# Kernel tuning notes

Measured on AMD Instinct MI355X. Metric: run time of the kernel, lower is better.

Reference implementation:

```python
"""One layer of a chunk-causal hybrid streaming-encoder trunk.

Layer (sandwich RMSNorm + adaLN shift/scale/gate from a per-sequence condition c):
  h = x + 0.5 * g1 * postRMS(SwiGLU_1(mod1(preRMS(x))))          # macaron half-FFN #1
  h = h + g2 * postRMS(Mixer(mod2(preRMS(h))))                    # parallel token mixers
  h = h + 0.5 * g3 * postRMS(SwiGLU_2(mod3(preRMS(h))))          # macaron half-FFN #2
Mixer: one combined input projection -> [stick-breaking q,k,v | differential q1q2,k1k2,v | gate_A | gate_B];
  branch A = stick-breaking attention (8 heads, strictly per-frame causal, no positions);
  branch B = differential attention (4 heads, two softmax maps, learned lambda, ALiBi, chunk-causal mask);
  each branch projected to D_MODEL, merged by per-channel sigmoid gates, then one output projection.
Inputs: x (BATCH, SEQ, D_MODEL) f32, c (BATCH, D_MODEL) f32, per-layer weights stacked on a DEPTH axis.
Output: (BATCH, SEQ, D_MODEL).
"""
import math
import jax, jax.numpy as jnp
from jax import lax
import numpy as np

D_MODEL = 1024
BATCH = 8
SEQ = 8192
DEPTH = 1

CHUNK = 64
Q_BLOCK = 128
SB_HEADS = 8
SB_HEAD_DIM = 64
SB_WIDTH = SB_HEADS * SB_HEAD_DIM
DA_HEADS = 4
DA_HEAD_DIM = 64
DA_V_DIM = 2 * DA_HEAD_DIM
DA_QK_WIDTH = DA_HEADS * 2 * DA_HEAD_DIM
DA_V_WIDTH = DA_HEADS * DA_V_DIM
D_FF = 2816
N_SUB = 3
EPS = 1e-6
NEG = -1e30
IN_SIZES = (SB_WIDTH, SB_WIDTH, SB_WIDTH, DA_QK_WIDTH, DA_QK_WIDTH, DA_V_WIDTH, D_MODEL, D_MODEL)
IN_WIDTH = sum(IN_SIZES)
IN_SPLITS = tuple(int(v) for v in np.cumsum(IN_SIZES)[:-1])


def rms_norm(x, g):
    x32 = x.astype(jnp.float32)
    y = x32 * lax.rsqrt(jnp.mean(x32 * x32, axis=-1, keepdims=True) + EPS)
    return (y * g.astype(jnp.float32)).astype(x.dtype)


def swiglu(u, w_gate, w_up, w_down):
    return (jax.nn.silu(u @ w_gate) * (u @ w_up)) @ w_down


def to_blocks(t):
    b, h, s, d = t.shape
    return t.reshape(b, h, s // Q_BLOCK, Q_BLOCK, d).transpose(2, 0, 1, 3, 4)


def from_blocks(t):
    nb, b, h, qb, d = t.shape
    return t.transpose(1, 2, 0, 3, 4).reshape(b, h, nb * qb, d)


def stick_breaking_attention(q, k, v):
    """q,k,v: (B, H, S, d). A[t,s] = beta_ts * prod_{s<j<t}(1-beta_tj), s < t."""
    s_len = q.shape[2]
    scale = 1.0 / math.sqrt(q.shape[-1])
    spos = jnp.arange(s_len)
    tpos = spos.reshape(s_len // Q_BLOCK, Q_BLOCK)

    def block(args):
        qi, ti = args
        z = jnp.einsum('bhqd,bhkd->bhqk', qi, k).astype(jnp.float32) * scale
        before = spos[None, :] < ti[:, None]
        log_fail = jnp.where(before, jax.nn.log_sigmoid(-z), 0.0)
        later = lax.cumsum(log_fail, axis=3, reverse=True) - log_fail
        w = jnp.where(before, jnp.exp(jax.nn.log_sigmoid(z) + later), 0.0)
        return jnp.einsum('bhqk,bhkd->bhqd', w.astype(v.dtype), v)

    return from_blocks(lax.map(block, (to_blocks(q), tpos)))


def differential_attention(q1, q2, k1, k2, v, lam):
    """q*,k*: (B, H, S, d); v: (B, H, S, 2d). (softmax1 - lam*softmax2) V with ALiBi, chunk-causal."""
    s_len = q1.shape[2]
    n_heads = q1.shape[1]
    scale = 1.0 / math.sqrt(q1.shape[-1])
    slopes = jnp.asarray(2.0 ** (-8.0 * (np.arange(n_heads) + 1) / n_heads), dtype=jnp.float32)
    spos = jnp.arange(s_len)
    tpos = spos.reshape(s_len // Q_BLOCK, Q_BLOCK)

    def block(args):
        qi1, qi2, ti = args
        allowed = (spos[None, :] // CHUNK) <= (ti[:, None] // CHUNK)
        dist = jnp.abs(ti[:, None] - spos[None, :]).astype(jnp.float32)
        bias = -slopes[:, None, None] * dist
        s1 = jnp.einsum('bhqd,bhkd->bhqk', qi1, k1).astype(jnp.float32) * scale + bias
        s2 = jnp.einsum('bhqd,bhkd->bhqk', qi2, k2).astype(jnp.float32) * scale + bias
        p = (jax.nn.softmax(jnp.where(allowed, s1, NEG), axis=-1)
             - lam * jax.nn.softmax(jnp.where(allowed, s2, NEG), axis=-1))
        return jnp.einsum('bhqk,bhkd->bhqd', p.astype(v.dtype), v)

    return from_blocks(lax.map(block, (to_blocks(q1), to_blocks(q2), tpos)))


def token_mixer(u, w_in, lq1, lk1, lq2, lk2, subln, w_branch_sb, w_branch_da, w_out, lambda_init):
    b, s, _ = u.shape
    proj = u @ w_in
    qa, ka, va, qd, kd, vd, ga, gd = jnp.split(proj, IN_SPLITS, axis=-1)

    def heads(t, h):
        return t.reshape(b, s, h, -1).transpose(0, 2, 1, 3)

    ya = stick_breaking_attention(heads(qa, SB_HEADS), heads(ka, SB_HEADS), heads(va, SB_HEADS))
    ya = ya.transpose(0, 2, 1, 3).reshape(b, s, SB_WIDTH)

    qd = qd.reshape(b, s, DA_HEADS, 2, DA_HEAD_DIM).transpose(0, 2, 3, 1, 4)
    kd = kd.reshape(b, s, DA_HEADS, 2, DA_HEAD_DIM).transpose(0, 2, 3, 1, 4)
    f32 = jnp.float32
    lam = (jnp.exp(jnp.sum(lq1.astype(f32) * lk1.astype(f32)))
           - jnp.exp(jnp.sum(lq2.astype(f32) * lk2.astype(f32))) + lambda_init)
    yd = differential_attention(qd[:, :, 0], qd[:, :, 1], kd[:, :, 0], kd[:, :, 1],
                                heads(vd, DA_HEADS), lam)
    yd = rms_norm(yd, subln) * (1.0 - lambda_init)
    yd = yd.transpose(0, 2, 1, 3).reshape(b, s, DA_V_WIDTH)

    merged = jax.nn.sigmoid(ga) * (ya @ w_branch_sb) + jax.nn.sigmoid(gd) * (yd @ w_branch_da)
    return merged @ w_out


def setup_inputs(seed: int = 0) -> dict:
    key = jax.random.key(seed)
    ks = jax.random.split(key, 24)
    f32 = jnp.float32

    def dense(k, shape, fan_in):
        return jax.random.normal(k, shape, f32) * fan_in ** -0.5

    L, D, F = DEPTH, D_MODEL, D_FF
    return {
        "x": jax.random.normal(ks[0], (BATCH, SEQ, D), f32),
        "c": jax.random.normal(ks[1], (BATCH, D), f32),
        "w_ada": dense(ks[2], (L, D, N_SUB * 3 * D), D),
        "b_ada": 0.01 * jax.random.normal(ks[3], (L, N_SUB * 3 * D), f32),
        "norm_pre": 1.0 + 0.05 * jax.random.normal(ks[4], (L, N_SUB, D), f32),
        "norm_post": 1.0 + 0.05 * jax.random.normal(ks[5], (L, N_SUB, D), f32),
        "ffn1_w_gate": dense(ks[6], (L, D, F), D),
        "ffn1_w_up": dense(ks[7], (L, D, F), D),
        "ffn1_w_down": dense(ks[8], (L, F, D), F),
        "w_in": dense(ks[9], (L, D, IN_WIDTH), D),
        "da_lambda_q1": 0.1 * jax.random.normal(ks[10], (L, DA_HEAD_DIM), f32),
        "da_lambda_k1": 0.1 * jax.random.normal(ks[11], (L, DA_HEAD_DIM), f32),
        "da_lambda_q2": 0.1 * jax.random.normal(ks[12], (L, DA_HEAD_DIM), f32),
        "da_lambda_k2": 0.1 * jax.random.normal(ks[13], (L, DA_HEAD_DIM), f32),
        "da_subln": 1.0 + 0.05 * jax.random.normal(ks[14], (L, DA_V_DIM), f32),
        "w_branch_sb": dense(ks[15], (L, SB_WIDTH, D), SB_WIDTH),
        "w_branch_da": dense(ks[16], (L, DA_V_WIDTH, D), DA_V_WIDTH),
        "w_out": dense(ks[17], (L, D, D), D),
        "ffn2_w_gate": dense(ks[18], (L, D, F), D),
        "ffn2_w_up": dense(ks[19], (L, D, F), D),
        "ffn2_w_down": dense(ks[20], (L, F, D), F),
    }


def reference(x, c, w_ada, b_ada, norm_pre, norm_post, ffn1_w_gate, ffn1_w_up, ffn1_w_down,
              w_in, da_lambda_q1, da_lambda_k1, da_lambda_q2, da_lambda_k2, da_subln,
              w_branch_sb, w_branch_da, w_out, ffn2_w_gate, ffn2_w_up, ffn2_w_down):
    b = x.shape[0]
    h = x
    for l in range(DEPTH):
        lambda_init = 0.8 - 0.6 * math.exp(-0.3 * l)
        mod = (jax.nn.silu(c) @ w_ada[l] + b_ada[l]).reshape(b, N_SUB, 3, D_MODEL)

        def sublayer(h, i, fn, resid_w):
            shift = mod[:, i, 0, None, :]
            scale = mod[:, i, 1, None, :]
            gate = mod[:, i, 2, None, :]
            u = rms_norm(h, norm_pre[l, i]) * (1.0 + scale) + shift
            return h + resid_w * gate * rms_norm(fn(u), norm_post[l, i])

        h = sublayer(h, 0, lambda u: swiglu(u, ffn1_w_gate[l], ffn1_w_up[l], ffn1_w_down[l]), 0.5)
        h = sublayer(h, 1, lambda u: token_mixer(u, w_in[l], da_lambda_q1[l], da_lambda_k1[l],
                                                 da_lambda_q2[l], da_lambda_k2[l], da_subln[l],
                                                 w_branch_sb[l], w_branch_da[l], w_out[l],
                                                 lambda_init), 1.0)
        h = sublayer(h, 2, lambda u: swiglu(u, ffn2_w_gate[l], ffn2_w_up[l], ffn2_w_down[l]), 0.5)
    return h
```

## Files before the change

### kernel.hip

```cpp
#include <hip/hip_runtime.h>
#include <hip/hip_cooperative_groups.h>
#include <cstdio>
#include <cstdint>
namespace cg = cooperative_groups;

#define LAS __attribute__((address_space(3)))
typedef unsigned short bf16_t;
typedef short bf16x8 __attribute__((ext_vector_type(8)));
typedef short s16x4 __attribute__((ext_vector_type(4)));
typedef float f32x4 __attribute__((ext_vector_type(4)));
typedef float f32x16 __attribute__((ext_vector_type(16)));
typedef unsigned u32x4 __attribute__((ext_vector_type(4)));
typedef unsigned u32x2 __attribute__((ext_vector_type(2)));

constexpr int DM = 1024, NB = 8, SEQ = 8192, MT = NB * SEQ, DFF = 2816, NGU = 2 * DFF, INW = 5120, NMOD = 9216;
constexpr float EPS = 1e-6f, LOG2E = 1.4426950408889634f, LN2 = 0.6931471805599453f;
constexpr float LAMBDA_INIT = 0.2f;

constexpr size_t MiB = 1u << 20;
constexpr size_t WS_MODP = 1 * MiB;
constexpr size_t WS_SS = 6 * MiB;
constexpr size_t WS_WGU1 = 10 * MiB, WS_WD1 = 21 * MiB, WS_WIN = 27 * MiB, WS_WSB = 37 * MiB, WS_WDA = 38 * MiB, WS_WOUT = 39 * MiB, WS_WGU2 = 41 * MiB, WS_WD2 = 52 * MiB;
constexpr size_t WS_U = 64 * MiB;
constexpr size_t WS_Y = 192 * MiB;
// ... 127 lines not shown
#undef PG8_SCHED
}

struct EpiSwiGLU {
    bf16_t* H;
    __device__ __forceinline__ void operator()(const f32x4 (&acc)[2][2][4][2], const Unit& u, int wr, int wc, int fr, int fq) const {
        const int row0 = u.pm * BM + wr * 64 + fr, col0 = u.pn * HALF + wc * 32 + 8 * fq;
#pragma unroll
        for (int ai = 0; ai < 2; ++ai)
#pragma unroll
            for (int m = 0; m < 4; ++m) {
                float o[8];
#pragma unroll
                for (int n = 0; n < 2; ++n)
#pragma unroll
                    for (int e = 0; e < 4; ++e) { const float gv = acc[ai][0][m][n][e], uv = acc[ai][1][m][n][e]; o[n * 4 + e] = gv * sigmoidf_(gv) * uv; }
                u32x4 w; w.x = cvt_pk_bf16(o[0], o[1]); w.y = cvt_pk_bf16(o[2], o[3]); w.z = cvt_pk_bf16(o[4], o[5]); w.w = cvt_pk_bf16(o[6], o[7]);
                *(u32x4*)(H + (size_t)(row0 + ai * HALF + m * 16) * DFF + col0) = w;
                asm volatile("" ::: "memory");
            }
    }
};
struct EpiProj {
    bf16_t* P;
    __device__ __forceinline__ void operator()(const f32x4 (&acc)[2][2][4][2], const Unit& u, int wr, int wc, int fr, int fq) const {
        const int row0 = u.pm * BM + wr * 64 + fr, col0 = u.pn * BM + wc * 32 + 8 * fq; const bool sg = (u.pn * BM >= 3072);
#pragma unroll
        for (int ai = 0; ai < 2; ++ai)
#pragma unroll
            for (int m = 0; m < 4; ++m) { bf16_t* rowp = P + (size_t)(row0 + ai * HALF + m * 16) * INW + col0;
#pragma unroll
                for (int bj = 0; bj < 2; ++bj) { f32x4 v0 = acc[ai][bj][m][0], v1 = acc[ai][bj][m][1];
                    if (sg) {
#pragma unroll
                        for (int e = 0; e < 4; ++e) { v0[e] = sigmoidf_(v0[e]); v1[e] = sigmoidf_(v1[e]); } }
                    u32x4 w; w.x = cvt_pk_bf16(v0[0], v0[1]); w.y = cvt_pk_bf16(v0[2], v0[3]); w.z = cvt_pk_bf16(v1[0], v1[1]); w.w = cvt_pk_bf16(v1[2], v1[3]);
                    *(u32x4*)(rowp + bj * HALF) = w; }
                asm volatile("" ::: "memory"); }
    }
};
struct EpiY {
    bf16_t* Y; float* SS;
    __device__ __forceinline__ void operator()(const f32x4 (&acc)[2][2][4][2], const Unit& u, int wr, int wc, int fr, int fq) const {
        const int row0 = u.pm * BM + wr * 64 + fr, col0 = u.pn * BM + wc * 32 + 8 * fq;
#pragma unroll
        for (int ai = 0; ai < 2; ++ai)
#pragma unroll
            for (int m = 0; m < 4; ++m) { const int row = row0 + ai * HALF + m * 16; bf16_t* rowp = Y + (size_t)row * DM + col0; float s = 0.f;
#pragma unroll
                for (int bj = 0; bj < 2; ++bj) { const f32x4 v0 = acc[ai][bj][m][0], v1 = acc[ai][bj][m][1];
                    s += (v0[0] * v0[0] + v0[1] * v0[1]) + (v0[2] * v0[2] + v0[3] * v0[3]) + (v1[0] * v1[0] + v1[1] * v1[1]) + (v1[2] * v1[2] + v1[3] * v1[3]);
                    u32x4 w; w.x = cvt_pk_bf16(v0[0], v0[1]); w.y = cvt_pk_bf16(v0[2], v0[3]); w.z = cvt_pk_bf16(v1[0], v1[1]); w.w = cvt_pk_bf16(v1[2], v1[3]);
                    *(u32x4*)(rowp + bj * HALF) = w; }
                s += __shfl_xor(s, 16); s += __shfl_xor(s, 32);
                if (fq == 0) SS[(size_t)row * 16 + u.pn * 4 + wc] = s;
                asm volatile("" ::: "memory"); }
    }
};
template <bool FIRST> struct EpiGate {
    bf16_t* Mg; const bf16_t* P; int gcol;
    __device__ __forceinline__ void operator()(const f32x4 (&acc)[2][2][4][2], const Unit& u, int wr, int wc, int fr, int fq) const {
        const int row0 = u.pm * BM + wr * 64 + fr, col0 = u.pn * BM + wc * 32 + 8 * fq;
#pragma unroll
        for (int ai = 0; ai < 2; ++ai)
#pragma unroll
            for (int m = 0; m < 4; ++m) { const size_t row = (size_t)(row0 + ai * HALF + m * 16);
#pragma unroll
                for (int bj = 0; bj < 2; ++bj) { const f32x4 v0 = acc[ai][bj][m][0], v1 = acc[ai][bj][m][1];
                    const u32x4 sgv = *(const u32x4*)(P + row * INW + gcol + col0 + bj * HALF);
                    float o[8];
                    o[0] = bf_lo(sgv.x) * v0[0]; o[1] = bf_hi(sgv.x) * v0[1]; o[2] = bf_lo(sgv.y) * v0[2]; o[3] = bf_hi(sgv.y) * v0[3];
                    o[4] = bf_lo(sgv.z) * v1[0]; o[5] = bf_hi(sgv.z) * v1[1]; o[6] = bf_lo(sgv.w) * v1[2]; o[7] = bf_hi(sgv.w) * v1[3];
                    bf16_t* dst = Mg + row * DM + col0 + bj * HALF;
                    if (!FIRST) { const u32x4 t = *(const u32x4*)dst;
                        o[0] += bf_lo(t.x); o[1] += bf_hi(t.x); o[2] += bf_lo(t.y); o[3] += bf_hi(t.y); o[4] += bf_lo(t.z); o[5] += bf_hi(t.z); o[6] += bf_lo(t.w); o[7] += bf_hi(t.w); }
                    u32x4 w; w.x = cvt_pk_bf16(o[0], o[1]); w.y = cvt_pk_bf16(o[2], o[3]); w.z = cvt_pk_bf16(o[4], o[5]); w.w = cvt_pk_bf16(o[6], o[7]);
                    *(u32x4*)dst = w; asm volatile("" ::: "memory"); } }
    }
};
}

namespace att {
template <int MODE> struct C {
    static constexpr int NMAP = MODE ? 2 : 1, KW = 64 * NMAP, VD = 64 * NMAP, KP = KW * 2 + 16, VP = 136, KBUF = 64 * KP, VBUF = VD * VP;
    static constexpr int OFF_K = 0, OFF_V = 2 * KBUF, OFF_Q = 2 * KBUF + 2 * VBUF, QP = KW * 2 + 16, QBUF = 32 * QP, TOTAL = OFF_Q + 8 * QBUF;
    static constexpr int NKT = (64 * (KW / 8)) / 512;
};
__device__ __forceinline__ int crow(int r, int hi) { return (r & 3) + 8 * (r >> 2) + 4 * hi; }

template <int MODE>
__device__ __forceinline__ void attn_unit(LAS unsigned char* lds, bf16_t* P, int b, int h, int qb, float lam, const float* subln, float slope) {
    typedef C<MODE> CF;
    constexpr int NMAP = CF::NMAP, KW = CF::KW, VD = CF::VD, KP = CF::KP, VP = CF::VP, QP = CF::QP, NDB = VD / 32;
    int tid_ = threadIdx.x; asm volatile("" : "+v"(tid_));
    const int tid = tid_, lane = tid & 63, q = lane & 31, hi = lane >> 5; const int w = __builtin_amdgcn_readfirstlane(tid >> 6);
    const int qcol = MODE ? 1536 + 128 * h : 64 * h, kcol = MODE ? 2048 + 128 * h : 512 + 64 * h, vcol = MODE ? 2560 + 128 * h : 1024 + 64 * h;
    const size_t rowbase = (size_t)b * SEQ;
    LAS unsigned char* Qw = lds + CF::OFF_Q + w * CF::QBUF;
    {
        constexpr int CPR = KW / 8, NQ = 32 * CPR / 64;
        u32x4 qv[NQ];
#pragma unroll
        for (int i = 0; i < NQ; ++i) { const int cid = lane + 64 * i, r = cid / CPR, ch = cid % CPR;
            qv[i] = *(const u32x4*)(P + (rowbase + qb * 256 + w * 32 + r) * INW + qcol + 8 * ch); }
#pragma unroll
        for (int i = 0; i < NQ; ++i) { const int cid = lane + 64 * i, r = cid / CPR, ch = cid % CPR;
            *(LAS u32x4*)(Qw + r * QP + 16 * ch) = qv[i]; }
    }
    u32x4 kreg[CF::NKT], vreg[2];
    const bool vact = (MODE == 1) || (tid < 256);
    const int vkp = tid & 31, vc = tid >> 5;
    unsigned koff[CF::NKT];
#pragma unroll
    for (int i_ = 0; i_ < CF::NKT; ++i_) { const int tk_ = tid + 512 * i_, key_ = tk_ / (KW / 8), ch_ = tk_ % (KW / 8); koff[i_] = (unsigned)(key_ * INW + kcol + 8 * ch_) * 2u; }
    const unsigned voff0 = (unsigned)(2 * vkp * INW + vcol + 8 * vc) * 2u;
    const char* const Pb = (const char*)(P + rowbase * INW);
#define ATT_LOAD(kt) do { const char* tb_ = Pb + (size_t)(kt) * (64 * INW * 2); \
        _Pragma("unroll") for (int i_ = 0; i_ < CF::NKT; ++i_) kreg[i_] = *(const u32x4*)(tb_ + koff[i_]); \
        if (vact) { vreg[0] = *(const u32x4*)(tb_ + voff0); vreg[1] = *(const u32x4*)(tb_ + voff0 + INW * 2); } } while (0)
#define ATT_STORE(buf) do { LAS unsigned char* kb_ = lds + CF::OFF_K + (buf) * CF::KBUF; LAS unsigned char* vb_ = lds + CF::OFF_V + (buf) * CF::VBUF; \
        _Pragma("unroll") for (int i_ = 0; i_ < CF::NKT; ++i_) { const int tk_ = tid + 512 * i_, key_ = tk_ / (KW / 8), ch_ = tk_ % (KW / 8); \
            *(LAS u32x4*)(kb_ + key_ * KP + 16 * ch_) = kreg[i_]; } \
        if (vact) { _Pragma("unroll") for (int e_ = 0; e_ < 4; ++e_) { const unsigned a_ = vreg[0][e_], b_ = vreg[1][e_]; \
            *(LAS unsigned*)(vb_ + (8 * vc + 2 * e_) * VP + 4 * vkp) = (a_ & 0xffffu) | (b_ << 16); \
            *(LAS unsigned*)(vb_ + (8 * vc + 2 * e_ + 1) * VP + 4 * vkp) = (a_ >> 16) | (b_ & 0xffff0000u); } } } while (0)

    const int nt = 4 * (qb + 1);
    ATT_LOAD(nt - 1);
    ATT_STORE(0);
    f32x16 o1[NDB], o2[NDB];
#pragma unroll
    for (int d = 0; d < NDB; ++d) { o1[d] = (f32x16){}; o2[d] = (f32x16){}; }
    float m1 = -INFINITY, m2 = -INFINITY, l1 = 0.f, l2 = 0.f, carry = 0.f;
    const int tpos = qb * 256 + w * 32 + q;
    bool wdone = false;
    __syncthreads();
    for (int it = 0; it < nt; ++it) {
        const int kt = nt - 1 - it, cur = it & 1;
        const bool active = (kt - 4 * qb) <= (w >> 1);
        if (active && !wdone) {
            LAS unsigned char* Kb = lds + CF::OFF_K + cur * CF::KBUF; LAS unsigned char* Vb = lds + CF::OFF_V + cur * CF::VBUF;
#pragma unroll
// ... 42 lines not shown
                    bf16x8 pk[2];
#pragma unroll
                    for (int j = 0; j < 2; ++j) { u32x4 pw; pw.x = cvt_pk_bf16(s[8 * j + 0], s[8 * j + 1]); pw.y = cvt_pk_bf16(s[8 * j + 2], s[8 * j + 3]);
                        pw.z = cvt_pk_bf16(s[8 * j + 4], s[8 * j + 5]); pw.w = cvt_pk_bf16(s[8 * j + 6], s[8 * j + 7]);
                        pk[j] = __builtin_bit_cast(bf16x8, pw); }
#pragma unroll
                    for (int d = 0; d < NDB; ++d)
#pragma unroll
                        for (int j = 0; j < 2; ++j) { const LAS unsigned char* vp = Vb + (32 * d + q) * VP + 2 * (32 * kh + 16 * j + 4 * hi);
                            const s16x4 lo = *(const LAS s16x4*)vp, hh = *(const LAS s16x4*)(vp + 16);
                            const bf16x8 vf = (bf16x8){lo[0], lo[1], lo[2], lo[3], hh[0], hh[1], hh[2], hh[3]};
                            if (mp) o2[d] = __builtin_amdgcn_mfma_f32_32x32x16_bf16(vf, pk[j], o2[d], 0, 0, 0);
                            else o1[d] = __builtin_amdgcn_mfma_f32_32x32x16_bf16(vf, pk[j], o1[d], 0, 0, 0); }
                    __builtin_amdgcn_sched_barrier(0);
                }
            }
            if (MODE == 0) wdone = __all(carry > 110.0f);
        }
        if (kt > 0) { ATT_LOAD(kt - 1); ATT_STORE(cur ^ 1); }
        if (MODE == 0) { if (__syncthreads_and(wdone ? 1 : 0)) break; } else __syncthreads();
    }
#undef ATT_LOAD
#undef ATT_STORE
    bf16_t* orow = P + (rowbase + qb * 256 + w * 32 + q) * INW + qcol;
    if (MODE == 1) {
        l1 += __shfl_xor(l1, 32); l2 += __shfl_xor(l2, 32);
        const float i1 = 1.0f / l1, i2 = lam / l2; float ss = 0.f;
#pragma unroll
        for (int d = 0; d < NDB; ++d)
#pragma unroll
            for (int r = 0; r < 16; ++r) { const float v = o1[d][r] * i1 - o2[d][r] * i2; o1[d][r] = v; ss += v * v; }
        ss += __shfl_xor(ss, 32);
        const float rs = (1.0f / sqrtf(ss * (1.0f / 128.0f) + EPS)) * (1.0f - LAMBDA_INIT);
#pragma unroll
        for (int d = 0; d < NDB; ++d)
#pragma unroll
            for (int gq = 0; gq < 4; ++gq) { const int dd = 32 * d + 8 * gq + 4 * hi; const f32x4 sl = *(const f32x4*)(subln + dd);
                u32x2 wv; wv.x = cvt_pk_bf16(o1[d][4 * gq] * rs * sl[0], o1[d][4 * gq + 1] * rs * sl[1]); wv.y = cvt_pk_bf16(o1[d][4 * gq + 2] * rs * sl[2], o1[d][4 * gq + 3] * rs * sl[3]);
                *(u32x2*)(orow + dd) = wv; }
    } else {
#pragma unroll
        for (int d = 0; d < NDB; ++d)
#pragma unroll
            for (int gq = 0; gq < 4; ++gq) { const int dd = 32 * d + 8 * gq + 4 * hi;
                u32x2 wv; wv.x = cvt_pk_bf16(o1[d][4 * gq], o1[d][4 * gq + 1]); wv.y = cvt_pk_bf16(o1[d][4 * gq + 2], o1[d][4 * gq + 3]);
                *(u32x2*)(orow + dd) = wv; }
    }
}
}

constexpr int NWAVES = 8, NTHREADS = 512;
constexpr int LDS_BYTES = 143360;
static_assert(att::C<1>::TOTAL <= LDS_BYTES && att::C<0>::TOTAL <= LDS_BYTES && pg8::STAGE_BYTES <= LDS_BYTES, "LDS map");

__device__ __forceinline__ void p0_transpose_item(const float* W, int K, int N, bf16_t* WT, int il  , LAS float* scr, int item, int lane) {
    const int nblk = N / 32, kb = item / nblk, nb = item % nblk, k0 = 64 * kb, n0 = 32 * nb;
#pragma unroll 8
    for (int i = 0; i < 32; ++i) { const int kk = 2 * i + (lane >> 5); scr[kk * 33 + (lane & 31)] = W[(size_t)(k0 + kk) * N + n0 + (lane & 31)]; }
    asm volatile("s_waitcnt lgkmcnt(0)" ::: "memory");
    const int c = lane & 7;
    const int rbase = il ? (256 * (n0 / 128) + 128 * (il - 1) + (n0 % 128)) : n0;
#pragma unroll
    for (int j = 0; j < 4; ++j) { const int n = (lane >> 3) + 8 * j; const LAS float* s = scr + (8 * c) * 33 + n;
        u32x4 o; o.x = cvt_pk_bf16(s[0 * 33], s[1 * 33]); o.y = cvt_pk_bf16(s[2 * 33], s[3 * 33]); o.z = cvt_pk_bf16(s[4 * 33], s[5 * 33]); o.w = cvt_pk_bf16(s[6 * 33], s[7 * 33]);
        *(u32x4*)(WT + (size_t)(rbase + n) * K + k0 + 8 * c) = o; }
    asm volatile("s_waitcnt lgkmcnt(0)" ::: "memory");
}

struct Args { const float* in[21]; float* out; float* modp; float* SS; bf16_t* Wgu[2]; bf16_t* Wd[2]; bf16_t* Win; bf16_t* Wsb; bf16_t* Wda; bf16_t* Wout; bf16_t* U; bf16_t* Y; bf16_t* BIG; };

template <bool HAS_Y, bool HAS_NEXT>
__device__ __forceinline__ void rowwise_phase(LAS unsigned char* lds, int vcu, int G, const float* hin, float* hout, const bf16_t* Y, const float* SS,
                                              const float* modp, const float* npost, const float* npre, int isub, float rw, bf16_t* U) {
    int tid_ = threadIdx.x; asm volatile("" : "+v"(tid_));
    const int tid = tid_, lane = tid & 63, wave = __builtin_amdgcn_readfirstlane(tid >> 6);
    LAS float* vA = (LAS float*)lds; LAS float* vB = vA + 1024; LAS float* vC = vB + 1024;
    for (int rb = vcu; rb < MT / 256; rb += G) {
        const int b = rb >> 5;
        for (int n = tid; n < DM; n += NTHREADS) {
            if (HAS_Y) { float gsum = 0.f;
#pragma unroll
                for (int kc = 0; kc < 16; ++kc) gsum += modp[(size_t)(kc * 8 + b) * NMOD + (isub * 3 + 2) * DM + n];
                vA[n] = rw * gsum * npost[isub * DM + n]; }
            if (HAS_NEXT) { const int jn = isub + 1; float sc = 0.f, sh = 0.f;
#pragma unroll
                for (int kc = 0; kc < 16; ++kc) { sh += modp[(size_t)(kc * 8 + b) * NMOD + (jn * 3 + 0) * DM + n]; sc += modp[(size_t)(kc * 8 + b) * NMOD + (jn * 3 + 1) * DM + n]; }
                vB[n] = npre[jn * DM + n] * (1.0f + sc); vC[n] = sh; }
        }
        __syncthreads();
        f32x4 a[4], bb[4], cc[4];
#pragma unroll
        for (int j = 0; j < 4; ++j) { const int c0 = 4 * lane + 256 * j;
// ... 17 lines not shown
                    *(f32x4*)(hout + row * DM + 4 * lane + 256 * j) = hv[j]; }
            }
            if (HAS_NEXT) {
                float s = 0.f;
#pragma unroll
                for (int j = 0; j < 4; ++j) s += (hv[j][0] * hv[j][0] + hv[j][1] * hv[j][1]) + (hv[j][2] * hv[j][2] + hv[j][3] * hv[j][3]);
                const float rs = 1.0f / sqrtf(wave_sum(s) * (1.0f / DM) + EPS);
#pragma unroll
                for (int j = 0; j < 4; ++j) { u32x2 o; o.x = cvt_pk_bf16(hv[j][0] * rs * bb[j][0] + cc[j][0], hv[j][1] * rs * bb[j][1] + cc[j][1]);
                    o.y = cvt_pk_bf16(hv[j][2] * rs * bb[j][2] + cc[j][2], hv[j][3] * rs * bb[j][3] + cc[j][3]);
                    *(u32x2*)(U + row * DM + 4 * lane + 256 * j) = o; }
            }
        }
        __syncthreads();
    }
}

__global__ void __launch_bounds__(NTHREADS, 2) fwd_megakernel(Args args) {
    extern __shared__ __attribute__((aligned(16))) unsigned char lds_raw[];
    LAS unsigned char* lds = (LAS unsigned char*)lds_raw;
    cg::grid_group grid = cg::this_grid();
    const int tid = threadIdx.x, lane = tid & 63, wave = __builtin_amdgcn_readfirstlane(tid >> 6);
    const int G = gridDim.x, bx = blockIdx.x; const int vcu = (G % 8 == 0) ? (bx % 8) * (G / 8) + bx / 8 : bx;
    {
        LAS float* scr = (LAS float*)(lds + wave * 8448);
        const int gw = vcu * NWAVES + wave, NGW = G * NWAVES;
        constexpr int I_G = (DM / 64) * (DFF / 32), I_D = (DFF / 64) * (DM / 32), I_IN = (DM / 64) * (INW / 32), I_BR = (512 / 64) * (DM / 32), I_O = (DM / 64) * (DM / 32);
        constexpr int NITEMS = 4 * I_G + 2 * I_D + I_IN + 2 * I_BR + I_O;
        for (int it = gw; it < NITEMS; it += NGW) {
            int r = it;
            if (r < I_G) { p0_transpose_item(args.in[6], DM, DFF, args.Wgu[0], 1, scr, r, lane); continue; } r -= I_G;
            if (r < I_G) { p0_transpose_item(args.in[7], DM, DFF, args.Wgu[0], 2, scr, r, lane); continue; } r -= I_G;
            if (r < I_G) { p0_transpose_item(args.in[18], DM, DFF, args.Wgu[1], 1, scr, r, lane); continue; } r -= I_G;
            if (r < I_G) { p0_transpose_item(args.in[19], DM, DFF, args.Wgu[1], 2, scr, r, lane); continue; } r -= I_G;
            if (r < I_D) { p0_transpose_item(args.in[8], DFF, DM, args.Wd[0], 0, scr, r, lane); continue; } r -= I_D;
            if (r < I_D) { p0_transpose_item(args.in[20], DFF, DM, args.Wd[1], 0, scr, r, lane); continue; } r -= I_D;
            if (r < I_IN) { p0_transpose_item(args.in[9], DM, INW, args.Win, 0, scr, r, lane); continue; } r -= I_IN;
            if (r < I_BR) { p0_transpose_item(args.in[15], 512, DM, args.Wsb, 0, scr, r, lane); continue; } r -= I_BR;
            if (r < I_BR) { p0_transpose_item(args.in[16], 512, DM, args.Wda, 0, scr, r, lane); continue; } r -= I_BR;
            p0_transpose_item(args.in[17], DM, DM, args.Wout, 0, scr, r, lane);
        }
        LAS float* sc = (LAS float*)(lds + 69632);
        for (int i = tid; i < NB * DM; i += NTHREADS) { const float cv = args.in[1][i]; sc[i] = cv * sigmoidf_(cv); }
        __syncthreads();
        for (int task = bx * NTHREADS + tid; task < 16 * NMOD; task += G * NTHREADS) {
            const int kc = task / NMOD, n = task % NMOD;
// ... 2 lines not shown
            for (int b = 0; b < 8; ++b) acc[b] = 0.f;
            for (int k = kc * 64; k < kc * 64 + 64; ++k) { const float wv = args.in[2][(size_t)k * NMOD + n];
#pragma unroll
                for (int b = 0; b < 8; ++b) acc[b] += sc[b * DM + k] * wv; }
            if (kc == 0) { const float bv = args.in[3][n];
#pragma unroll
                for (int b = 0; b < 8; ++b) acc[b] += bv; }
#pragma unroll
            for (int b = 0; b < 8; ++b) args.modp[(size_t)(kc * 8 + b) * NMOD + n] = acc[b];
        }
    }
    grid.sync();
    rowwise_phase<false, true>(lds, vcu, G, args.in[0], nullptr, nullptr, nullptr, args.modp, args.in[5], args.in[4], -1, 0.f, args.U);
    grid.sync();

    for (int f = 0; f < 2; ++f) {
        { pg8::Gemm g{args.U, args.Wgu[f], MT, NGU, DM, DM}; pg8::StaticOrder S; S.init(MT, NGU, G, bx); pg8::EpiSwiGLU E{args.BIG}; pg8::gemm_phase(lds, g, S, E); }
        grid.sync();
        { pg8::Gemm g{args.BIG, args.Wd[f], MT, DM, DFF, DFF}; pg8::StaticOrder S; S.init(MT, DM, G, bx); pg8::EpiY E{args.Y, args.SS}; pg8::gemm_phase(lds, g, S, E); }
        grid.sync();
        if (f == 0) {
            rowwise_phase<true, true>(lds, vcu, G, args.in[0], args.out, args.Y, args.SS, args.modp, args.in[5], args.in[4], 0, 0.5f, args.U);
            grid.sync();
            { pg8::Gemm g{args.U, args.Win, MT, INW, DM, DM}; pg8::StaticOrder S; S.init(MT, INW, G, bx); pg8::EpiProj E{args.BIG}; pg8::gemm_phase(lds, g, S, E); }
            grid.sync();
            {
                float d1 = 0.f, d2 = 0.f;
                for (int i = 0; i < 64; ++i) { d1 += args.in[10][i] * args.in[11][i]; d2 += args.in[12][i] * args.in[13][i]; }
                const float lam = expf(d1) - expf(d2) + LAMBDA_INIT;
                for (int i = 0;; ++i) {
                    int bh, qb;
                    if (G == 256) { if (i >= 4) break; const int s = vcu & 7; bh = vcu >> 3; qb = (i == 0) ? 31 - s : (i == 1) ? 16 + s : (i == 2) ? 15 - s : s; }
                    else { const int L = i * G + bx; if (L >= 1024) break; bh = L & 31; qb = 31 - (L >> 5); }
                    const int hh = bh & 3; const float slope = exp2f(-2.0f * (float)(hh + 1));
                    att::attn_unit<1>(lds, args.BIG, bh >> 2, hh, qb, lam, args.in[14], slope);
                }
                for (int i = 0;; ++i) {
                    const int L = i * G + vcu; if (L >= 2048) break;
                    const int bh = L >> 5, qb = L & 31;
                    att::attn_unit<0>(lds, args.BIG, bh >> 3, bh & 7, qb, 0.f, nullptr, 0.f);
                }
            }
            grid.sync();
            { pg8::Gemm g{args.BIG, args.Wsb, MT, DM, 512, INW}; pg8::StaticOrder S; S.init(MT, DM, G, bx); pg8::EpiGate<true> E{args.U, args.BIG, 3072}; pg8::gemm_phase(lds, g, S, E); }
            __syncthreads();
            { pg8::Gemm g{args.BIG + 1536, args.Wda, MT, DM, 512, INW}; pg8::StaticOrder S; S.init(MT, DM, G, bx); pg8::EpiGate<false> E{args.U, args.BIG, 4096}; pg8::gemm_phase(lds, g, S, E); }
            grid.sync();
            { pg8::Gemm g{args.U, args.Wout, MT, DM, DM, DM}; pg8::StaticOrder S; S.init(MT, DM, G, bx); pg8::EpiY E{args.Y, args.SS}; pg8::gemm_phase(lds, g, S, E); }
            grid.sync();
            rowwise_phase<true, true>(lds, vcu, G, args.out, args.out, args.Y, args.SS, args.modp, args.in[5], args.in[4], 1, 1.0f, args.U);
            grid.sync();
        } else {
            rowwise_phase<true, false>(lds, vcu, G, args.out, args.out, args.Y, args.SS, args.modp, args.in[5], args.in[4], 2, 0.5f, nullptr);
        }
    }
}

extern "C" void kernel_launch(void* const* d_in, const int* in_sizes, int n_in, void* d_out, int out_size, void* d_ws, size_t ws_size, hipStream_t stream) {
    static int grid = 0;
    if (grid == 0) {
        if (n_in != 21 || in_sizes[0] != MT * DM || out_size != MT * DM || ws_size < WS_END) {
            fprintf(stderr, "kernel_launch: unexpected shapes (n_in %d in0 %d out %d ws %zu); nothing launched\n", n_in, n_in > 0 ? in_sizes[0] : -1, out_size, ws_size); grid = -1; return; }
        int dev = 0, cus = 0, per_cu = 0;
        hipGetDevice(&dev);
        hipDeviceGetAttribute(&cus, hipDeviceAttributeMultiprocessorCount, dev);
        if (hipFuncSetAttribute((const void*)fwd_megakernel, hipFuncAttributeMaxDynamicSharedMemorySize, LDS_BYTES) != hipSuccess) fprintf(stderr, "kernel_launch: hipFuncSetAttribute failed\n");
        if (hipOccupancyMaxActiveBlocksPerMultiprocessor(&per_cu, (const void*)fwd_megakernel, NTHREADS, LDS_BYTES) != hipSuccess || per_cu < 1) { fprintf(stderr, "kernel_launch: occupancy query gave %d\n", per_cu); per_cu = 1; }
        (void)hipGetLastError();
        grid = cus * 1;
        if (grid <= 0) grid = 256;
    }
    if (grid < 0) return;
    Args a{};
    for (int i = 0; i < 21; ++i) a.in[i] = (const float*)d_in[i];
    unsigned char* ws = (unsigned char*)d_ws;
    a.out = (float*)d_out; a.modp = (float*)(ws + WS_MODP); a.SS = (float*)(ws + WS_SS);
    a.Wgu[0] = (bf16_t*)(ws + WS_WGU1); a.Wgu[1] = (bf16_t*)(ws + WS_WGU2); a.Wd[0] = (bf16_t*)(ws + WS_WD1); a.Wd[1] = (bf16_t*)(ws + WS_WD2);
    a.Win = (bf16_t*)(ws + WS_WIN); a.Wsb = (bf16_t*)(ws + WS_WSB); a.Wda = (bf16_t*)(ws + WS_WDA); a.Wout = (bf16_t*)(ws + WS_WOUT);
    a.U = (bf16_t*)(ws + WS_U); a.Y = (bf16_t*)(ws + WS_Y); a.BIG = (bf16_t*)(ws + WS_BIG);
    void* kargs[] = {&a};
    hipError_t e = hipLaunchCooperativeKernel((const void*)fwd_megakernel, dim3(grid), dim3(NTHREADS), kargs, LDS_BYTES, stream);
    if (e != hipSuccess) fprintf(stderr, "cooperative launch failed: %s (grid %d)\n", hipGetErrorString(e), grid);
}
```

Baseline: 5.481 ms.

## Split mixer projection into per-head Q/KV buffers, add dedicated diff-attn kernel with dynamic scheduling

The input-projection epilogue now writes stick-breaking and differential Q, K/V into separate per-(batch,head) contiguous buffers, and writes the sigmoid gates into their own array, replacing the single wide strided row layout. A new specialized differential-attention unit uses global-to-LDS DMA, swizzled LDS, transpose reads and 32x32 MFMA. Attention work items are now handed out through an atomic counter instead of a static assignment. Branch outputs go to separate buffers that feed the branch GEMMs. The goal is contiguous attention loads and better load balance across CUs. The cost is more epilogue address arithmetic and extra workspace.

```diff
diff --git a/kernel.hip b/kernel.hip
--- a/kernel.hip
+++ b/kernel.hip
@@ -173,20 +173,27 @@
     }
 };
 struct EpiProj {
-    bf16_t* P;
+    bf16_t *Qsb, *KVsb, *Qda, *KVda, *Gt;
     __device__ __forceinline__ void operator()(const f32x4 (&acc)[2][2][4][2], const Unit& u, int wr, int wc, int fr, int fq) const {
-        const int row0 = u.pm * BM + wr * 64 + fr, col0 = u.pn * BM + wc * 32 + 8 * fq; const bool sg = (u.pn * BM >= 3072);
+        const int row0 = u.pm * BM + wr * 64 + fr; const int cbase = u.pn * BM; const bool sg = (cbase >= 3072);
 #pragma unroll
         for (int ai = 0; ai < 2; ++ai)
 #pragma unroll
-            for (int m = 0; m < 4; ++m) { bf16_t* rowp = P + (size_t)(row0 + ai * HALF + m * 16) * INW + col0;
+            for (int m = 0; m < 4; ++m) { const int row = row0 + ai * HALF + m * 16; const int b = row >> 13, t = row & (SEQ - 1);
 #pragma unroll
                 for (int bj = 0; bj < 2; ++bj) { f32x4 v0 = acc[ai][bj][m][0], v1 = acc[ai][bj][m][1];
+                    const int c = cbase + bj * HALF + wc * 32 + 8 * fq;
+                    bf16_t* dst;
+                    if (cbase < 1536) { const int sec = c >> 9, cc = c & 511, h = cc >> 6, wv = cc & 63; const size_t ri = (size_t)(b * 8 + h) * SEQ + t;
+                        dst = (sec == 0) ? Qsb + ri * 64 + wv : KVsb + ri * 128 + (sec == 2 ? 64 : 0) + wv; }
+                    else if (cbase < 3072) { const int c2 = c - 1536, sec = c2 >> 9, cc = c2 & 511, h = cc >> 7, wv = cc & 127; const size_t ri = (size_t)(b * 4 + h) * SEQ + t;
+                        dst = (sec == 0) ? Qda + ri * 128 + wv : KVda + ri * 256 + (sec == 2 ? 128 : 0) + wv; }
+                    else dst = Gt + (size_t)row * 2048 + (c - 3072);
                     if (sg) {
 #pragma unroll
                         for (int e = 0; e < 4; ++e) { v0[e] = sigmoidf_(v0[e]); v1[e] = sigmoidf_(v1[e]); } }
                     u32x4 w; w.x = cvt_pk_bf16(v0[0], v0[1]); w.y = cvt_pk_bf16(v0[2], v0[3]); w.z = cvt_pk_bf16(v1[0], v1[1]); w.w = cvt_pk_bf16(v1[2], v1[3]);
-                    *(u32x4*)(rowp + bj * HALF) = w; }
+                    *(u32x4*)dst = w; }
                 asm volatile("" ::: "memory"); }
     }
 };
@@ -209,7 +216,7 @@
     }
 };
 template <bool FIRST> struct EpiGate {
-    bf16_t* Mg; const bf16_t* P; int gcol;
+    bf16_t* Mg; const bf16_t* Gt; int gcol;
     __device__ __forceinline__ void operator()(const f32x4 (&acc)[2][2][4][2], const Unit& u, int wr, int wc, int fr, int fq) const {
         const int row0 = u.pm * BM + wr * 64 + fr, col0 = u.pn * BM + wc * 32 + 8 * fq;
 #pragma unroll
@@ -218,7 +225,7 @@
             for (int m = 0; m < 4; ++m) { const size_t row = (size_t)(row0 + ai * HALF + m * 16);
 #pragma unroll
                 for (int bj = 0; bj < 2; ++bj) { const f32x4 v0 = acc[ai][bj][m][0], v1 = acc[ai][bj][m][1];
-                    const u32x4 sgv = *(const u32x4*)(P + row * INW + gcol + col0 + bj * HALF);
+                    const u32x4 sgv = *(const u32x4*)(Gt + row * 2048 + gcol + col0 + bj * HALF);
                     float o[8];
                     o[0] = bf_lo(sgv.x) * v0[0]; o[1] = bf_hi(sgv.x) * v0[1]; o[2] = bf_lo(sgv.y) * v0[2]; o[3] = bf_hi(sgv.y) * v0[3];
                     o[4] = bf_lo(sgv.z) * v1[0]; o[5] = bf_hi(sgv.z) * v1[1]; o[6] = bf_lo(sgv.w) * v1[2]; o[7] = bf_hi(sgv.w) * v1[3];
@@ -240,20 +247,19 @@
 __device__ __forceinline__ int crow(int r, int hi) { return (r & 3) + 8 * (r >> 2) + 4 * hi; }
 
 template <int MODE>
-__device__ __forceinline__ void attn_unit(LAS unsigned char* lds, bf16_t* P, int b, int h, int qb, float lam, const float* subln, float slope) {
+__device__ __forceinline__ void attn_unit(LAS unsigned char* lds, const bf16_t* Qp  , const bf16_t* KVp  , bf16_t* Op  , int qb, float lam, const float* subln, float slope) {
     typedef C<MODE> CF;
     constexpr int NMAP = CF::NMAP, KW = CF::KW, VD = CF::VD, KP = CF::KP, VP = CF::VP, QP = CF::QP, NDB = VD / 32;
     int tid_ = threadIdx.x; asm volatile("" : "+v"(tid_));
     const int tid = tid_, lane = tid & 63, q = lane & 31, hi = lane >> 5; const int w = __builtin_amdgcn_readfirstlane(tid >> 6);
-    const int qcol = MODE ? 1536 + 128 * h : 64 * h, kcol = MODE ? 2048 + 128 * h : 512 + 64 * h, vcol = MODE ? 2560 + 128 * h : 1024 + 64 * h;
-    const size_t rowbase = (size_t)b * SEQ;
+    constexpr int QPITCH = KW, KVPITCH = KW + VD, OPITCH = 512;
     LAS unsigned char* Qw = lds + CF::OFF_Q + w * CF::QBUF;
     {
         constexpr int CPR = KW / 8, NQ = 32 * CPR / 64;
         u32x4 qv[NQ];
 #pragma unroll
         for (int i = 0; i < NQ; ++i) { const int cid = lane + 64 * i, r = cid / CPR, ch = cid % CPR;
-            qv[i] = *(const u32x4*)(P + (rowbase + qb * 256 + w * 32 + r) * INW + qcol + 8 * ch); }
+            qv[i] = *(const u32x4*)(Qp + (size_t)(qb * 256 + w * 32 + r) * QPITCH + 8 * ch); }
 #pragma unroll
         for (int i = 0; i < NQ; ++i) { const int cid = lane + 64 * i, r = cid / CPR, ch = cid % CPR;
             *(LAS u32x4*)(Qw + r * QP + 16 * ch) = qv[i]; }
@@ -263,12 +269,12 @@
     const int vkp = tid & 31, vc = tid >> 5;
     unsigned koff[CF::NKT];
 #pragma unroll
-    for (int i_ = 0; i_ < CF::NKT; ++i_) { const int tk_ = tid + 512 * i_, key_ = tk_ / (KW / 8), ch_ = tk_ % (KW / 8); koff[i_] = (unsigned)(key_ * INW + kcol + 8 * ch_) * 2u; }
-    const unsigned voff0 = (unsigned)(2 * vkp * INW + vcol + 8 * vc) * 2u;
-    const char* const Pb = (const char*)(P + rowbase * INW);
-#define ATT_LOAD(kt) do { const char* tb_ = Pb + (size_t)(kt) * (64 * INW * 2); \
+    for (int i_ = 0; i_ < CF::NKT; ++i_) { const int tk_ = tid + 512 * i_, key_ = tk_ / (KW / 8), ch_ = tk_ % (KW / 8); koff[i_] = (unsigned)(key_ * KVPITCH + 8 * ch_) * 2u; }
+    const unsigned voff0 = (unsigned)(2 * vkp * KVPITCH + KW + 8 * vc) * 2u;
+    const char* const Pb = (const char*)KVp;
+#define ATT_LOAD(kt) do { const char* tb_ = Pb + (size_t)(kt) * (64 * KVPITCH * 2); \
         _Pragma("unroll") for (int i_ = 0; i_ < CF::NKT; ++i_) kreg[i_] = *(const u32x4*)(tb_ + koff[i_]); \
-        if (vact) { vreg[0] = *(const u32x4*)(tb_ + voff0); vreg[1] = *(const u32x4*)(tb_ + voff0 + INW * 2); } } while (0)
+        if (vact) { vreg[0] = *(const u32x4*)(tb_ + voff0); vreg[1] = *(const u32x4*)(tb_ + voff0 + KVPITCH * 2); } } while (0)
 #define ATT_STORE(buf) do { LAS unsigned char* kb_ = lds + CF::OFF_K + (buf) * CF::KBUF; LAS unsigned char* vb_ = lds + CF::OFF_V + (buf) * CF::VBUF; \
         _Pragma("unroll") for (int i_ = 0; i_ < CF::NKT; ++i_) { const int tk_ = tid + 512 * i_, key_ = tk_ / (KW / 8), ch_ = tk_ % (KW / 8); \
             *(LAS u32x4*)(kb_ + key_ * KP + 16 * ch_) = kreg[i_]; } \
@@ -357,7 +363,7 @@
     }
 #undef ATT_LOAD
 #undef ATT_STORE
-    bf16_t* orow = P + (rowbase + qb * 256 + w * 32 + q) * INW + qcol;
+    bf16_t* orow = Op + (size_t)(qb * 256 + w * 32 + q) * OPITCH;
     if (MODE == 1) {
         l1 += __shfl_xor(l1, 32); l2 += __shfl_xor(l2, 32);
         const float i1 = 1.0f / l1, i2 = lam / l2; float ss = 0.f;
@@ -382,11 +388,156 @@
                 *(u32x2*)(orow + dd) = wv; }
     }
 }
+
+constexpr int DA_KB = 0, DA_VB = 32768, DA_Q = 65536, DA_QP = 272, DA_QBUF = 32 * DA_QP, DA_TOTAL = DA_Q + 8 * DA_QBUF;
+typedef short v4i16_t __attribute__((ext_vector_type(4)));
+__device__ __forceinline__ s16x4 vtr(const LAS unsigned char* p) { return __builtin_bit_cast(s16x4, __builtin_amdgcn_ds_read_tr16_b64_v4i16((LAS v4i16_t*)p)); }
+__device__ __forceinline__ float max3f(float a, float b, float c) { return fmaxf(fmaxf(a, b), c); }
+
+__device__ __forceinline__ void da_unit(LAS unsigned char* lds, const bf16_t* Qp  , const bf16_t* KVp  , bf16_t* Op  , int qb, float lam, const float* subln, float slope) {
+    int tid_ = threadIdx.x; asm volatile("" : "+v"(tid_));
+    const int tid = tid_, lane = tid & 63, q = lane & 31, hi = lane >> 5; const int w = __builtin_amdgcn_readfirstlane(tid >> 6);
+    LAS unsigned char* Qw = lds + DA_Q + w * DA_QBUF;
+    const unsigned ldsb = (unsigned)(uintptr_t)lds;
+    unsigned voff[2];
+#pragma unroll
+    for (int i = 0; i < 2; ++i) { const int row = 8 * w + 4 * i + (lane >> 4); const int f = ((row & 3) << 2) | ((row >> 2) & 3); voff[i] = (unsigned)(row * 512 + 16 * ((lane & 15) ^ f)); }
+    const char* const Pb = (const char*)KVp;
+#define DA_DMA(kt, buf) do { const char* tb_ = Pb + (size_t)(kt) * (64 * 512); \
+        _Pragma("unroll") for (int i_ = 0; i_ < 2; ++i_) { glds_s(tb_, voff[i_], ldsb + (unsigned)(DA_KB + (buf) * 16384 + (2 * w + i_) * 1024)); \
+            glds_s(tb_ + 256, voff[i_], ldsb + (unsigned)(DA_VB + (buf) * 16384 + (2 * w + i_) * 1024)); } } while (0)
+    const int nt = 4 * (qb + 1);
+    DA_DMA(nt - 1, 0);
+    {
+        const float c1 = 0.125f * LOG2E;
+#pragma unroll
+        for (int i = 0; i < 8; ++i) { const int cid = lane + 64 * i, r = cid >> 4, ch = cid & 15;
+            u32x4 v = *(const u32x4*)(Qp + (size_t)(qb * 256 + w * 32 + r) * 128 + 8 * ch);
+            v.x = cvt_pk_bf16(bf_lo(v.x) * c1, bf_hi(v.x) * c1); v.y = cvt_pk_bf16(bf_lo(v.y) * c1, bf_hi(v.y) * c1);
+            v.z = cvt_pk_bf16(bf_lo(v.z) * c1, bf_hi(v.z) * c1); v.w = cvt_pk_bf16(bf_lo(v.w) * c1, bf_hi(v.w) * c1);
+            *(LAS u32x4*)(Qw + r * DA_QP + 16 * ch) = v; }
+    }
+    f32x16 o1[4], o2[4];
+#pragma unroll
+    for (int d = 0; d < 4; ++d) { o1[d] = (f32x16){}; o2[d] = (f32x16){}; }
+    float m1 = -INFINITY, m2 = -INFINITY, l1 = 0.f, l2 = 0.f;
+    const int tpos = qb * 256 + w * 32 + q;
+    const float c2 = slope * LOG2E;
+    const int F16 = 16 * (((q & 3) << 2) | ((q >> 2) & 3));
+    const int kq = 256 * q;
+    const int qq = (lane & 15) >> 2, g1 = (lane >> 4) & 1, pp = lane & 3;
+    const int A0 = 256 * (4 * hi + qq) + 8 * (pp & 1);
+    const int vbase0 = A0 + 16 * ((2 * g1 + (pp >> 1)) ^ hi), vbase1 = A0 + 2048 + 16 * ((2 * g1 + (pp >> 1)) ^ (hi + 2));
+    asm volatile("s_waitcnt vmcnt(0)" ::: "memory");
+    __syncthreads();
+#define DS_RD128(dst, addr, imm) asm volatile("ds_read_b128 %0, %1 offset:%c2" : "=&v"(dst) : "v"(addr), "i"(imm) : "memory")
+#define DS_RDTR(dst, addr, imm) asm volatile("ds_read_b64_tr_b16 %0, %1 offset:%c2" : "=&v"(dst) : "v"(addr), "i"(imm) : "memory")
+    const unsigned FH = (unsigned)(F16 ^ (16 * hi));
+    const unsigned qaddr = (unsigned)(uintptr_t)Qw + (unsigned)(q * DA_QP + 16 * hi);
+    const unsigned xq = 64u * (unsigned)qq;
+#define DA_ISSUE_KQ(mp, kh) do { _Pragma("unroll") for (int d0_ = 0; d0_ < 4; ++d0_) { const unsigned ka_ = kcur + ((unsigned)(128 * (mp) + 32 * d0_) ^ FH); \
+        DS_RD128(kf[d0_], ka_, 8192 * (kh)); DS_RD128(qf[d0_], qaddr, 128 * (mp) + 32 * d0_); } } while (0)
+    for (int it = 0; it < nt; ++it) {
+        const int kt = nt - 1 - it, cur = it & 1;
+        if (kt > 0) DA_DMA(kt - 1, cur ^ 1);
+        if ((kt - 4 * qb) <= (w >> 1)) {
+            const bool band = kt >= 4 * qb;
+            const unsigned kcur = ldsb + (unsigned)(DA_KB + cur * 16384 + kq);
+            const unsigned vcur = ldsb + (unsigned)(DA_VB + cur * 16384);
+#pragma unroll
+            for (int st = 0; st < 4; ++st) {
+                const int mp = st >> 1, kh = 1 - (st & 1);
+                f32x16 s = (f32x16){};
+                {
+                    bf16x8 kf[4], qf[4];
+                    DA_ISSUE_KQ(mp, kh);
+                    asm volatile("s_waitcnt lgkmcnt(0)" : "+v"(kf[0]), "+v"(kf[1]), "+v"(kf[2]), "+v"(kf[3]), "+v"(qf[0]), "+v"(qf[1]), "+v"(qf[2]), "+v"(qf[3]) :: "memory");
+#pragma unroll
+                    for (int d0 = 0; d0 < 4; ++d0) s = __builtin_amdgcn_mfma_f32_32x32x16_bf16(kf[d0], qf[d0], s, 0, 0, 0);
+                }
+                float off;
+                if (band) { const float dbase = (float)(tpos - kt * 64 - 32 * kh - 4 * hi);
+#pragma unroll
+                    for (int r = 0; r < 16; ++r) s[r] = s[r] - c2 * fabsf(dbase - (float)crow(r, 0));
+                    off = 0.f;
+                } else {
+#pragma unroll
+                    for (int r = 0; r < 16; ++r) s[r] = fmaf(c2, (float)crow(r, 0), s[r]);
+                    off = c2 * (float)(kt * 64 + 32 * kh + 4 * hi - tpos);
+                }
+                float mx = max3f(s[0], s[1], s[2]);
+#pragma unroll
+                for (int r = 3; r < 15; r += 2) mx = max3f(mx, s[r], s[r + 1]);
+                mx = fmaxf(mx, s[15]) + off;
+                { auto rr = __builtin_amdgcn_permlane32_swap(__float_as_uint(mx), __float_as_uint(mx), false, false); mx = fmaxf(__uint_as_float(rr[0]), __uint_as_float(rr[1])); }
+                float& mref = mp ? m2 : m1; float& lref = mp ? l2 : l1;
+                if (!__all(mx - mref < -160.0f)) {
+                    s16x4 va_lo[4], va_hi[4], vb_lo[4], vb_hi[4];
+#define DA_ISSUE_V(lo_, hi_, dbase_) do { _Pragma("unroll") for (int d_ = 0; d_ < 2; ++d_) { const unsigned xd_ = vcur + ((unsigned)(64 * ((dbase_) + d_)) ^ xq); const unsigned a0_ = xd_ + (unsigned)vbase0, a1_ = xd_ + (unsigned)vbase1; \
+                        _Pragma("unroll") for (int j_ = 0; j_ < 2; ++j_) { DS_RDTR(lo_[2 * d_ + j_], a0_, 8192 * kh + 4096 * j_); DS_RDTR(hi_[2 * d_ + j_], a1_, 8192 * kh + 4096 * j_); } } } while (0)
+                    DA_ISSUE_V(va_lo, va_hi, 0);
+                    const float mnew = fmaxf(mref, mx);
+                    if (__any(mnew > mref)) { const float alpha = fast_exp2(mref - mnew); lref *= alpha;
+#pragma unroll
+                        for (int d = 0; d < 4; ++d) { if (mp) o2[d] *= alpha; else o1[d] *= alpha; }
+                        mref = mnew; }
+                    const float dd = off - mnew; float ps = 0.f;
+#pragma unroll
+                    for (int r = 0; r < 16; ++r) { const float p = fast_exp2(s[r] + dd); s[r] = p; ps += p; }
+                    lref += ps;
+                    bf16x8 pk[2];
+#pragma unroll
+                    for (int j = 0; j < 2; ++j) { u32x4 pw; pw.x = cvt_pk_bf16(s[8 * j + 0], s[8 * j + 1]); pw.y = cvt_pk_bf16(s[8 * j + 2], s[8 * j + 3]);
+                        pw.z = cvt_pk_bf16(s[8 * j + 4], s[8 * j + 5]); pw.w = cvt_pk_bf16(s[8 * j + 6], s[8 * j + 7]);
+                        pk[j] = __builtin_bit_cast(bf16x8, pw); }
+                    DA_ISSUE_V(vb_lo, vb_hi, 2);
+                    asm volatile("s_waitcnt lgkmcnt(8)" : "+v"(va_lo[0]), "+v"(va_lo[1]), "+v"(va_lo[2]), "+v"(va_lo[3]), "+v"(va_hi[0]), "+v"(va_hi[1]), "+v"(va_hi[2]), "+v"(va_hi[3]) :: "memory");
+#pragma unroll
+                    for (int d = 0; d < 2; ++d)
+#pragma unroll
+                        for (int j = 0; j < 2; ++j) { const s16x4 lo = va_lo[2 * d + j], hh = va_hi[2 * d + j];
+                            const bf16x8 vf = (bf16x8){lo[0], lo[1], lo[2], lo[3], hh[0], hh[1], hh[2], hh[3]};
+                            if (mp) o2[d] = __builtin_amdgcn_mfma_f32_32x32x16_bf16(vf, pk[j], o2[d], 0, 0, 0);
+                            else o1[d] = __builtin_amdgcn_mfma_f32_32x32x16_bf16(vf, pk[j], o1[d], 0, 0, 0); }
+                    asm volatile("s_waitcnt lgkmcnt(0)" : "+v"(vb_lo[0]), "+v"(vb_lo[1]), "+v"(vb_lo[2]), "+v"(vb_lo[3]), "+v"(vb_hi[0]), "+v"(vb_hi[1]), "+v"(vb_hi[2]), "+v"(vb_hi[3]) :: "memory");
+#pragma unroll
+                    for (int d = 0; d < 2; ++d)
+#pragma unroll
+                        for (int j = 0; j < 2; ++j) { const s16x4 lo = vb_lo[2 * d + j], hh = vb_hi[2 * d + j];
+                            const bf16x8 vf = (bf16x8){lo[0], lo[1], lo[2], lo[3], hh[0], hh[1], hh[2], hh[3]};
+                            if (mp) o2[2 + d] = __builtin_amdgcn_mfma_f32_32x32x16_bf16(vf, pk[j], o2[2 + d], 0, 0, 0);
+                            else o1[2 + d] = __builtin_amdgcn_mfma_f32_32x32x16_bf16(vf, pk[j], o1[2 + d], 0, 0, 0); }
+#undef DA_ISSUE_V
+                }
+                __builtin_amdgcn_sched_barrier(0);
+            }
+        }
+        asm volatile("s_waitcnt vmcnt(0)" ::: "memory");
+        __syncthreads();
+    }
+#undef DA_ISSUE_KQ
+#undef DA_DMA
+    bf16_t* orow = Op + (size_t)(qb * 256 + w * 32 + q) * 512;
+    l1 += __shfl_xor(l1, 32); l2 += __shfl_xor(l2, 32);
+    const float i1 = 1.0f / l1, i2 = lam / l2; float ss = 0.f;
+#pragma unroll
+    for (int d = 0; d < 4; ++d)
+#pragma unroll
+        for (int r = 0; r < 16; ++r) { const float v = o1[d][r] * i1 - o2[d][r] * i2; o1[d][r] = v; ss += v * v; }
+    ss += __shfl_xor(ss, 32);
+    const float rs = (1.0f / sqrtf(ss * (1.0f / 128.0f) + EPS)) * (1.0f - LAMBDA_INIT);
+#pragma unroll
+    for (int d = 0; d < 4; ++d)
+#pragma unroll
+        for (int gq = 0; gq < 4; ++gq) { const int dd = 32 * d + 8 * gq + 4 * hi; const f32x4 sl = *(const f32x4*)(subln + dd);
+            u32x2 wv; wv.x = cvt_pk_bf16(o1[d][4 * gq] * rs * sl[0], o1[d][4 * gq + 1] * rs * sl[1]); wv.y = cvt_pk_bf16(o1[d][4 * gq + 2] * rs * sl[2], o1[d][4 * gq + 3] * rs * sl[3]);
+            *(u32x2*)(orow + dd) = wv; }
+}
 }
 
 constexpr int NWAVES = 8, NTHREADS = 512;
 constexpr int LDS_BYTES = 143360;
-static_assert(att::C<1>::TOTAL <= LDS_BYTES && att::C<0>::TOTAL <= LDS_BYTES && pg8::STAGE_BYTES <= LDS_BYTES, "LDS map");
+static_assert(att::DA_TOTAL <= LDS_BYTES && att::C<0>::TOTAL <= LDS_BYTES && pg8::STAGE_BYTES <= LDS_BYTES, "LDS map");
 
 __device__ __forceinline__ void p0_transpose_item(const float* W, int K, int N, bf16_t* WT, int il  , LAS float* scr, int item, int lane) {
     const int nblk = N / 32, kb = item / nblk, nb = item % nblk, k0 = 64 * kb, n0 = 32 * nb;
@@ -402,7 +553,7 @@
     asm volatile("s_waitcnt lgkmcnt(0)" ::: "memory");
 }
 
-struct Args { const float* in[21]; float* out; float* modp; float* SS; bf16_t* Wgu[2]; bf16_t* Wd[2]; bf16_t* Win; bf16_t* Wsb; bf16_t* Wda; bf16_t* Wout; bf16_t* U; bf16_t* Y; bf16_t* BIG; };
+struct Args { const float* in[21]; float* out; float* modp; float* SS; bf16_t* Wgu[2]; bf16_t* Wd[2]; bf16_t* Win; bf16_t* Wsb; bf16_t* Wda; bf16_t* Wout; bf16_t* U; bf16_t* Y; bf16_t* BIG; bf16_t* Qsb; bf16_t* KVsb; bf16_t* Qda; bf16_t* KVda; bf16_t* Gt; bf16_t* ya; bf16_t* yd; unsigned* ctr; };
 
 template <bool HAS_Y, bool HAS_NEXT>
 __device__ __forceinline__ void rowwise_phase(LAS unsigned char* lds, int vcu, int G, const float* hin, float* hout, const bf16_t* Y, const float* SS,
@@ -466,6 +617,7 @@
     cg::grid_group grid = cg::this_grid();
     const int tid = threadIdx.x, lane = tid & 63, wave = __builtin_amdgcn_readfirstlane(tid >> 6);
     const int G = gridDim.x, bx = blockIdx.x; const int vcu = (G % 8 == 0) ? (bx % 8) * (G / 8) + bx / 8 : bx;
+    if (bx == 0 && tid == 0) __hip_atomic_store(args.ctr, 0u, __ATOMIC_RELAXED, __HIP_MEMORY_SCOPE_AGENT);
     {
         LAS float* scr = (LAS float*)(lds + wave * 8448);
         const int gw = vcu * NWAVES + wave, NGW = G * NWAVES;
@@ -514,29 +666,29 @@
         if (f == 0) {
             rowwise_phase<true, true>(lds, vcu, G, args.in[0], args.out, args.Y, args.SS, args.modp, args.in[5], args.in[4], 0, 0.5f, args.U);
             grid.sync();
-            { pg8::Gemm g{args.U, args.Win, MT, INW, DM, DM}; pg8::StaticOrder S; S.init(MT, INW, G, bx); pg8::EpiProj E{args.BIG}; pg8::gemm_phase(lds, g, S, E); }
+            { pg8::Gemm g{args.U, args.Win, MT, INW, DM, DM}; pg8::StaticOrder S; S.init(MT, INW, G, bx); pg8::EpiProj E{args.Qsb, args.KVsb, args.Qda, args.KVda, args.Gt}; pg8::gemm_phase(lds, g, S, E); }
             grid.sync();
             {
                 float d1 = 0.f, d2 = 0.f;
                 for (int i = 0; i < 64; ++i) { d1 += args.in[10][i] * args.in[11][i]; d2 += args.in[12][i] * args.in[13][i]; }
                 const float lam = expf(d1) - expf(d2) + LAMBDA_INIT;
-                for (int i = 0;; ++i) {
-                    int bh, qb;
-                    if (G == 256) { if (i >= 4) break; const int s = vcu & 7; bh = vcu >> 3; qb = (i == 0) ? 31 - s : (i == 1) ? 16 + s : (i == 2) ? 15 - s : s; }
-                    else { const int L = i * G + bx; if (L >= 1024) break; bh = L & 31; qb = 31 - (L >> 5); }
-                    const int hh = bh & 3; const float slope = exp2f(-2.0f * (float)(hh + 1));
-                    att::attn_unit<1>(lds, args.BIG, bh >> 2, hh, qb, lam, args.in[14], slope);
-                }
-                for (int i = 0;; ++i) {
-                    const int L = i * G + vcu; if (L >= 2048) break;
-                    const int bh = L >> 5, qb = L & 31;
-                    att::attn_unit<0>(lds, args.BIG, bh >> 3, bh & 7, qb, 0.f, nullptr, 0.f);
+                LAS unsigned* slot = (LAS unsigned*)(lds + (LDS_BYTES - 16));
+                for (;;) {
+                    if (tid == 0) *slot = __hip_atomic_fetch_add(args.ctr, 1u, __ATOMIC_RELAXED, __HIP_MEMORY_SCOPE_AGENT);
+                    __syncthreads();
+                    const unsigned u = *slot;
+                    __syncthreads();
+                    if (u >= 3072u) break;
+                    if (u < 1024u) { const int qb = 31 - (int)(u >> 5), bh = (int)(u & 31u), hh = bh & 3; const float slope = exp2f(-2.0f * (float)(hh + 1));
+                        att::da_unit(lds, args.Qda + (size_t)bh * SEQ * 128, args.KVda + (size_t)bh * SEQ * 256, args.yd + (size_t)(bh >> 2) * SEQ * 512 + 128 * hh, qb, lam, args.in[14], slope);
+                    } else { const int v = (int)u - 1024, bh = v >> 5, qb = 31 - (v & 31);
+                        att::attn_unit<0>(lds, args.Qsb + (size_t)bh * SEQ * 64, args.KVsb + (size_t)bh * SEQ * 128, args.ya + (size_t)(bh >> 3) * SEQ * 512 + 64 * (bh & 7), qb, 0.f, nullptr, 0.f); }
                 }
             }
             grid.sync();
-            { pg8::Gemm g{args.BIG, args.Wsb, MT, DM, 512, INW}; pg8::StaticOrder S; S.init(MT, DM, G, bx); pg8::EpiGate<true> E{args.U, args.BIG, 3072}; pg8::gemm_phase(lds, g, S, E); }
+            { pg8::Gemm g{args.ya, args.Wsb, MT, DM, 512, 512}; pg8::StaticOrder S; S.init(MT, DM, G, bx); pg8::EpiGate<true> E{args.U, args.Gt, 0}; pg8::gemm_phase(lds, g, S, E); }
             __syncthreads();
-            { pg8::Gemm g{args.BIG + 1536, args.Wda, MT, DM, 512, INW}; pg8::StaticOrder S; S.init(MT, DM, G, bx); pg8::EpiGate<false> E{args.U, args.BIG, 4096}; pg8::gemm_phase(lds, g, S, E); }
+            { pg8::Gemm g{args.yd, args.Wda, MT, DM, 512, 512}; pg8::StaticOrder S; S.init(MT, DM, G, bx); pg8::EpiGate<false> E{args.U, args.Gt, 1024}; pg8::gemm_phase(lds, g, S, E); }
             grid.sync();
             { pg8::Gemm g{args.U, args.Wout, MT, DM, DM, DM}; pg8::StaticOrder S; S.init(MT, DM, G, bx); pg8::EpiY E{args.Y, args.SS}; pg8::gemm_phase(lds, g, S, E); }
             grid.sync();
@@ -570,6 +722,9 @@
     a.Wgu[0] = (bf16_t*)(ws + WS_WGU1); a.Wgu[1] = (bf16_t*)(ws + WS_WGU2); a.Wd[0] = (bf16_t*)(ws + WS_WD1); a.Wd[1] = (bf16_t*)(ws + WS_WD2);
     a.Win = (bf16_t*)(ws + WS_WIN); a.Wsb = (bf16_t*)(ws + WS_WSB); a.Wda = (bf16_t*)(ws + WS_WDA); a.Wout = (bf16_t*)(ws + WS_WOUT);
     a.U = (bf16_t*)(ws + WS_U); a.Y = (bf16_t*)(ws + WS_Y); a.BIG = (bf16_t*)(ws + WS_BIG);
+    a.Qsb = (bf16_t*)(ws + WS_BIG); a.KVsb = (bf16_t*)(ws + WS_BIG + 64 * MiB); a.Qda = (bf16_t*)(ws + WS_BIG + 192 * MiB); a.KVda = (bf16_t*)(ws + WS_BIG + 256 * MiB); a.Gt = (bf16_t*)(ws + WS_BIG + 384 * MiB);
+    a.ctr = (unsigned*)ws;
+    a.ya = (bf16_t*)(ws + WS_Y); a.yd = (bf16_t*)(ws + WS_Y + 64 * MiB);
     void* kargs[] = {&a};
     hipError_t e = hipLaunchCooperativeKernel((const void*)fwd_megakernel, dim3(grid), dim3(NTHREADS), kargs, LDS_BYTES, stream);
     if (e != hipSuccess) fprintf(stderr, "cooperative launch failed: %s (grid %d)\n", hipGetErrorString(e), grid);
```

Measured after the change: 5.058 ms. 1.08x faster.
